# Optimization experiments

Hardware: AMD Instinct MI355X
Metric: run time of the kernel (lower is better)

## Reference

```python
import jax, jax.numpy as jnp
from jax import lax
import numpy as np

D_MODEL = 1024
BATCH = 16
SEQ = 4096
DEPTH = 4

GRID_W = 64
N_EVEN = (DEPTH + 1) // 2
N_ODD = DEPTH // 2
REC_HEAD_DIM = 128
A_WIDTH = D_MODEL // 2
A_HEADS = A_WIDTH // REC_HEAD_DIM
A_DK = REC_HEAD_DIM
A_KEY = A_HEADS * A_DK
B_WIDTH = D_MODEL - A_WIDTH
B_HEADS = B_WIDTH // REC_HEAD_DIM
B_DH = REC_HEAD_DIM
MIX_WIDTH = A_WIDTH + B_WIDTH
_IN_SIZES = (A_KEY, A_KEY, A_KEY, A_WIDTH, A_WIDTH,
             B_WIDTH, B_WIDTH, B_WIDTH, B_WIDTH, 4 * B_HEADS)
IN_COLS = 3 * A_KEY + 2 * A_WIDTH + 4 * B_WIDTH + 4 * B_HEADS
CHUNK = 64
CONV_W = 5
NA_DH = 32
NA_HEADS = D_MODEL // NA_DH
WIN_R = 8
WIN_C = 16
COL_BLOCK = 16
COL_BAND = COL_BLOCK + WIN_C
FFN_HIDDEN = -(-8 * D_MODEL // (3 * 256)) * 256
ALPHA = (2.0 * DEPTH) ** 0.25
BETA = (8.0 * DEPTH) ** -0.25
LN_EPS = 1e-5
GN_EPS = 1e-6
NEG_BIG = -1e30
LB_FLOOR = 1e-30


def _heads(t, n_heads):
    b, s, _ = t.shape
    return t.reshape(b, s, n_heads, -1).transpose(0, 2, 1, 3)


def _merge(t):
    b, n, s, d = t.shape
    return t.transpose(0, 2, 1, 3).reshape(b, s, n * d)


def _to_chunks(t):
    b, h, s = t.shape[:3]
    return jnp.moveaxis(t.reshape(b, h, s // CHUNK, CHUNK, *t.shape[3:]), 2, 0)


def _from_chunks(t):
    t = jnp.moveaxis(t, 0, 2)
    return t.reshape(t.shape[0], t.shape[1], -1, *t.shape[4:])


def _flip(t):
    return jnp.flip(t, axis=2)


def _bidirectional(scan_fn, fwd_args, bwd_args):
    return scan_fn(*fwd_args) + _flip(scan_fn(*[_flip(a) for a in bwd_args]))


def _hgrn2_scan(q, k, v, log_f):
    bsz, nh, _, dk = q.shape
    dv = v.shape[-1]
    mask = jnp.tril(jnp.ones((CHUNK, CHUNK), bool))[:, :, None]

    def step(state, xs):
        qc, kc, vc, lfc = xs
        b = jnp.cumsum(lfc, axis=2)
        rel = b[:, :, :, None, :] - b[:, :, None, :, :]
        decay = jnp.exp(jnp.where(mask, rel, NEG_BIG))
        scores = jnp.einsum('bhtd,bhsd,bhtsd->bhts', qc, kc, decay)
        o = (jnp.einsum('bhts,bhsv->bhtv', scores, vc)
             + jnp.einsum('bhtd,bhdv->bhtv', qc * jnp.exp(b), state))
        b_last = b[:, :, -1:, :]
        state = (jnp.exp(b_last[:, :, 0, :])[..., None] * state
                 + jnp.einsum('bhsd,bhsv->bhdv', kc * jnp.exp(b_last - b), vc))
        return state, o

    s0 = jnp.zeros((bsz, nh, dk, dv), jnp.float32)
    _, o = lax.scan(step, s0, (_to_chunks(q), _to_chunks(k), _to_chunks(v), _to_chunks(log_f)))
    return _from_chunks(o)


def _mlstm_scan(q, k, v, log_i, log_f):
    bsz, nh, _, dh = q.shape
    mask = jnp.tril(jnp.ones((CHUNK, CHUNK), bool))

    def step(carry, xs):
        c_st, n_st, m_st = carry
        qc, kc, vc, ic, fc = xs
        b = jnp.cumsum(fc, axis=-1)
        d_intra = jnp.where(mask, b[..., :, None] - b[..., None, :] + ic[..., None, :], NEG_BIG)
        d_inter = b + m_st[..., None]
        m_t = jnp.maximum(d_inter, jnp.max(d_intra, axis=-1))
        w_intra = jnp.exp(d_intra - m_t[..., None])
        w_inter = jnp.exp(d_inter - m_t)
        qk = jnp.einsum('bhtd,bhsd->bhts', qc, kc) * w_intra
        num = (jnp.einsum('bhts,bhsv->bhtv', qk, vc)
               + w_inter[..., None] * jnp.einsum('bhtd,bhdv->bhtv', qc, c_st))
        den = jnp.sum(qk, axis=-1) + w_inter * jnp.einsum('bhtd,bhd->bht', qc, n_st)
        h = num / jnp.maximum(jnp.abs(den), jnp.exp(-m_t))[..., None]
        b_last = b[..., -1]
        g = b_last[..., None] - b + ic
        m_new = jnp.maximum(b_last + m_st, jnp.max(g, axis=-1))
        w_old = jnp.exp(b_last + m_st - m_new)
        w_s = jnp.exp(g - m_new[..., None])
        c_st = w_old[..., None, None] * c_st + jnp.einsum('bhs,bhsd,bhsv->bhdv', w_s, kc, vc)
        n_st = w_old[..., None] * n_st + jnp.einsum('bhs,bhsd->bhd', w_s, kc)
        return (c_st, n_st, m_new), h

    carry0 = (jnp.zeros((bsz, nh, dh, dh), jnp.float32),
              jnp.zeros((bsz, nh, dh), jnp.float32),
              jnp.zeros((bsz, nh), jnp.float32))
    _, h = lax.scan(step, carry0, (_to_chunks(q), _to_chunks(k), _to_chunks(v),
                                   _to_chunks(log_i), _to_chunks(log_f)))
    return _from_chunks(h)


def _centred_dwconv(t, w):
    pad = CONV_W // 2
    s = t.shape[1]
    tp = jnp.pad(t, ((0, 0), (pad, pad), (0, 0)))
    out = tp[:, 0:s] * w[0]
    for j in range(1, CONV_W):
        out = out + tp[:, j:j + s] * w[j]
    return out


def _even_mixer(x, w_in, gate_bias, lb_fwd, lb_bwd, conv_w, gn_a, gn_b, w_out):
    f32 = jnp.float32
    proj = x @ w_in
    (aq, af_f, af_b, ai, ag, bq, bk, bv, bo, bg) = jnp.split(
        proj, np.cumsum(_IN_SIZES)[:-1].tolist(), axis=-1)

    q_a = _heads(aq, A_HEADS).astype(f32)
    v_a = _heads(ai, A_HEADS).astype(f32)

    def log_forget(z, lb):
        lb = lb.reshape(A_HEADS, 1, A_DK)
        return jnp.logaddexp(jnp.log(jnp.maximum(lb, LB_FLOOR)), jnp.log1p(-lb)
                             + jax.nn.log_sigmoid(_heads(z, A_HEADS).astype(f32)))

    lf_f = log_forget(af_f, lb_fwd)
    lf_b = log_forget(af_b, lb_bwd)
    o_a = _bidirectional(_hgrn2_scan, (q_a, -jnp.expm1(lf_f), v_a, lf_f),
                         (q_a, -jnp.expm1(lf_b), v_a, lf_b))
    o_a = o_a * lax.rsqrt(jnp.mean(jnp.square(o_a), -1, keepdims=True) + GN_EPS)
    o_a = _merge(o_a) * gn_a * jax.nn.silu(ag.astype(f32))

    qk = jax.nn.silu(_centred_dwconv(jnp.concatenate([bq, bk], -1), conv_w))
    q_b = _heads(qk[..., :B_WIDTH], B_HEADS).astype(f32)
    k_b = _heads(qk[..., B_WIDTH:], B_HEADS).astype(f32) * (B_DH ** -0.5)
    v_b = _heads(bv, B_HEADS).astype(f32)
    gates = (bg + gate_bias).astype(f32)
    gates = gates.reshape(gates.shape[0], gates.shape[1], 4, B_HEADS).transpose(2, 0, 3, 1)
    li_f, li_b = gates[0], gates[1]
    lfm_f, lfm_b = jax.nn.log_sigmoid(gates[2]), jax.nn.log_sigmoid(gates[3])
    h_b = _bidirectional(_mlstm_scan, (q_b, k_b, v_b, li_f, lfm_f),
                         (q_b, k_b, v_b, li_b, lfm_b))
    mu = jnp.mean(h_b, -1, keepdims=True)
    h_b = (h_b - mu) * lax.rsqrt(jnp.mean(jnp.square(h_b - mu), -1, keepdims=True) + GN_EPS)
    h_b = _merge(h_b) * gn_b * jax.nn.sigmoid(bo.astype(f32))

    return jnp.concatenate([o_a, h_b], -1).astype(x.dtype) @ w_out


def _neighbourhood_attention(x, w_qkv, rpb, w_out):
    bsz, seq, _ = x.shape
    rows = seq // GRID_W
    wr = min(WIN_R, rows)
    qkv = (x @ w_qkv).reshape(bsz, rows, GRID_W, 3, NA_HEADS, NA_DH)
    qkv = qkv.transpose(3, 0, 4, 1, 2, 5)
    q, k, v = qkv[0] * (NA_DH ** -0.5), qkv[1], qkv[2]

    n_cb = GRID_W // COL_BLOCK
    qcol = np.arange(GRID_W).reshape(n_cb, COL_BLOCK)
    c0 = np.clip(qcol - WIN_C // 2, 0, GRID_W - WIN_C)
    band = np.clip(c0[:, 0], 0, GRID_W - COL_BAND)[:, None] + np.arange(COL_BAND)
    col_valid = (band[:, None, :] >= c0[:, :, None]) & (band[:, None, :] < c0[:, :, None] + WIN_C)
    col_idx = np.clip(band[:, None, :] - qcol[:, :, None] + WIN_C - 1, 0, 2 * WIN_C - 2)
    valid = jnp.asarray(col_valid)[:, :, None, :]
    rpb_c = rpb.astype(jnp.float32)[:, :, col_idx]

    def one_row(r):
        r0 = jnp.clip(r - wr // 2, 0, rows - wr)
        kr = lax.dynamic_slice_in_dim(k, r0, wr, axis=2)[:, :, :, band]
        vr = lax.dynamic_slice_in_dim(v, r0, wr, axis=2)[:, :, :, band]
        qr = lax.dynamic_index_in_dim(q, r, axis=2, keepdims=False)
        qr = qr.reshape(bsz, NA_HEADS, n_cb, COL_BLOCK, NA_DH)
        row_idx = r0 + jnp.arange(wr) - r + WIN_R - 1
        bias = jnp.take(rpb_c, row_idx, axis=1).transpose(0, 2, 3, 1, 4)
        s = jnp.einsum('bhnqd,bhrnkd->bhnqrk', qr, kr).astype(jnp.float32) + bias
        s = jnp.where(valid, s, NEG_BIG).reshape(bsz, NA_HEADS, n_cb, COL_BLOCK, wr * COL_BAND)
        p = jax.nn.softmax(s, axis=-1).reshape(bsz, NA_HEADS, n_cb, COL_BLOCK, wr, COL_BAND)
        o = jnp.einsum('bhnqrk,bhrnkd->bhnqd', p.astype(v.dtype), vr)
        return o.reshape(bsz, NA_HEADS, GRID_W, NA_DH)

    o = lax.map(one_row, jnp.arange(rows))
    o = o.transpose(1, 0, 3, 2, 4).reshape(bsz, seq, D_MODEL)
    return o @ w_out


def _layer_norm(t, g, b):
    t32 = t.astype(jnp.float32)
    mu = jnp.mean(t32, -1, keepdims=True)
    var = jnp.mean(jnp.square(t32 - mu), -1, keepdims=True)
    return ((t32 - mu) * lax.rsqrt(var + LN_EPS) * g + b).astype(t.dtype)


def _swiglu(t, wg, wu, wd):
    return (jax.nn.silu(t @ wg) * (t @ wu)) @ wd


def setup_inputs(seed: int = 0) -> dict:
    key = jax.random.key(seed)
    ks = jax.random.split(key, 20)
    f32 = jnp.float32

    def nrm(k, shape, scale):
        return jax.random.normal(k, shape, f32) * scale

    x = nrm(ks[0], (BATCH, SEQ, D_MODEL), 1.0)
    w_in_even = nrm(ks[1], (N_EVEN, D_MODEL, IN_COLS), D_MODEL ** -0.5)
    f_bias = jnp.tile(jnp.linspace(3.0, 6.0, B_HEADS, dtype=f32), 2)
    gate_bias_even = jnp.concatenate(
        [nrm(ks[2], (N_EVEN, 2 * B_HEADS), 0.1),
         f_bias + nrm(ks[3], (N_EVEN, 2 * B_HEADS), 0.1)], axis=-1)
    lb_raw = nrm(ks[4], (2, N_EVEN, A_KEY), 0.5)
    conv_qk = nrm(ks[5], (N_EVEN, CONV_W, 2 * B_WIDTH), CONV_W ** -0.5)
    gn_hgrn = 1.0 + nrm(ks[6], (N_EVEN, A_WIDTH), 0.02)
    gn_mlstm = 1.0 + nrm(ks[7], (N_EVEN, B_WIDTH), 0.02)
    w_out_even = nrm(ks[8], (N_EVEN, MIX_WIDTH, D_MODEL), BETA * MIX_WIDTH ** -0.5)
    w_qkv_odd = nrm(ks[9], (N_ODD, D_MODEL, 3 * D_MODEL), D_MODEL ** -0.5)
    rpb_odd = nrm(ks[10], (N_ODD, NA_HEADS, 2 * WIN_R - 1, 2 * WIN_C - 1), 0.05)
    w_out_odd = nrm(ks[11], (N_ODD, D_MODEL, D_MODEL), BETA * D_MODEL ** -0.5)
    ln_mix_g = 1.0 + nrm(ks[12], (DEPTH, D_MODEL), 0.02)
    ln_mix_b = nrm(ks[13], (DEPTH, D_MODEL), 0.02)
    ln_ffn_g = 1.0 + nrm(ks[14], (DEPTH, D_MODEL), 0.02)
    ln_ffn_b = nrm(ks[15], (DEPTH, D_MODEL), 0.02)
    w_ffn_gate = nrm(ks[16], (DEPTH, D_MODEL, FFN_HIDDEN), D_MODEL ** -0.5)
    w_ffn_up = nrm(ks[17], (DEPTH, D_MODEL, FFN_HIDDEN), D_MODEL ** -0.5)
    w_ffn_down = nrm(ks[18], (DEPTH, FFN_HIDDEN, D_MODEL), BETA * FFN_HIDDEN ** -0.5)
    return {"x": x, "w_in_even": w_in_even, "gate_bias_even": gate_bias_even,
            "lb_raw": lb_raw, "conv_qk": conv_qk, "gn_hgrn": gn_hgrn, "gn_mlstm": gn_mlstm,
            "w_out_even": w_out_even, "w_qkv_odd": w_qkv_odd, "rpb_odd": rpb_odd,
            "w_out_odd": w_out_odd, "ln_mix_g": ln_mix_g, "ln_mix_b": ln_mix_b,
# ... rest of the reference not shown
```

## Files before the change

kernel.hip:

```cpp
#include <hip/hip_runtime.h>
#include <hip/hip_cooperative_groups.h>
#include <cstdio>
#include <cstdint>
namespace cg = cooperative_groups;

#define LAS __attribute__((address_space(3)))
typedef unsigned short bf16_t;
typedef short bf16x8 __attribute__((ext_vector_type(8)));
typedef float f32x4 __attribute__((ext_vector_type(4)));
typedef unsigned u32x4 __attribute__((ext_vector_type(4)));
typedef unsigned u32x2 __attribute__((ext_vector_type(2)));
typedef short s16x4 __attribute__((ext_vector_type(4)));

constexpr int SEQ = 4096, DM = 1024, NTOK = 65536, NPANEL = 256;
constexpr int INC = 4624, INP = 4864, QKVN = 3072, FF = 2816, GUN = 5632;
constexpr int C_AQ = 0, C_AFF = 512, C_AFB = 1024, C_AI = 1536, C_AG = 2048, C_BQ = 2560, C_BK = 3072, C_BV = 3584, C_BO = 4096, C_BG = 4608;
constexpr float ALPHA = 1.681792830507429f;
constexpr float LN_EPS = 1e-5f, GN_EPS = 1e-6f;
constexpr size_t W_IN_ELEMS = (size_t)INP * DM, W_OUT_ELEMS = (size_t)DM * DM, W_GU_ELEMS = (size_t)GUN * DM, W_D_ELEMS = (size_t)DM * FF;
constexpr size_t OFF_WOUT = W_IN_ELEMS, OFF_WGU = OFF_WOUT + W_OUT_ELEMS, OFF_WD = OFF_WGU + W_GU_ELEMS, LAYER_W_ELEMS = OFF_WD + W_D_ELEMS;
constexpr size_t WS_WT = 0, WS_HB = WS_WT + 4 * LAYER_W_ELEMS * 2, WS_PROJ = WS_HB + (size_t)NTOK * DM * 2, WS_MIX = WS_PROJ + (size_t)NTOK * INP * 2, WS_END = WS_MIX + (size_t)NTOK * DM * 2;
constexpr size_t WS_BAR = WS_END, WS_TOTAL = WS_BAR + 16384;
constexpr int LDS_BYTES = 131072 + 16;

struct Params {
    const float* in[18];
    float* out;
    unsigned char* ws;
};

typedef float f32x2 __attribute__((ext_vector_type(2)));
typedef __bf16 bf16x2v __attribute__((ext_vector_type(2)));
__device__ __forceinline__ unsigned pk2(float lo, float hi) { const f32x2 f = {lo, hi}; const bf16x2v b = __builtin_convertvector(f, bf16x2v); return __builtin_bit_cast(unsigned, b); }
__device__ __forceinline__ float bf_lo(unsigned u) { return __uint_as_float(u << 16); }
__device__ __forceinline__ float bf_hi(unsigned u) { return __uint_as_float(u & 0xffff0000u); }
typedef _Float16 f16x2v __attribute__((ext_vector_type(2)));
__device__ __forceinline__ unsigned pkh2(float lo, float hi) { const f32x2 f = {lo, hi}; const f16x2v h = __builtin_convertvector(f, f16x2v); return __builtin_bit_cast(unsigned, h); }
__device__ __forceinline__ float h_lo(unsigned u) { const f16x2v h = __builtin_bit_cast(f16x2v, u); return (float)h[0]; }
__device__ __forceinline__ float h_hi(unsigned u) { const f16x2v h = __builtin_bit_cast(f16x2v, u); return (float)h[1]; }
__device__ __forceinline__ float bf1(bf16_t b) { return __uint_as_float(((unsigned)b) << 16); }
__device__ __forceinline__ float logf_(float x) { return __builtin_amdgcn_logf(x) * 0.6931471805599453f; }
__device__ __forceinline__ float exp2f_(float x) { return __builtin_amdgcn_exp2f(x); }
__device__ __forceinline__ float log2f_(float x) { return __builtin_amdgcn_logf(x); }
__device__ __forceinline__ float rcpf_(float x) { return __builtin_amdgcn_rcpf(x); }
__device__ __forceinline__ float sigmoidf_(float x) { return rcpf_(1.0f + __expf(-x)); }
__device__ __forceinline__ float siluf_(float x) { return x * rcpf_(1.0f + __expf(-x)); }
__device__ __forceinline__ int lane_id() { int l; asm volatile("v_mbcnt_lo_u32_b32 %0, -1, 0\n\tv_mbcnt_hi_u32_b32 %0, -1, %0" : "=v"(l)); return l; }
__device__ __forceinline__ int tid_fresh(int wv) { int t = wv * 64 + lane_id(); asm volatile("" : "+v"(t)); return t; }
__device__ __forceinline__ float wave_sum(float v) {
#pragma unroll
    for (int o = 1; o < 64; o <<= 1) v += __shfl_xor(v, o);
    return v;
}

namespace pg8 {
constexpr int BM = 256, BK = 64, HALF = 128, HTB = HALF * BK * 2, NXCD = 8, WGM = 8;
__device__ __forceinline__ int lds_byte(int r, int c) { const int st = (r >> 4) * 2 + (c >> 5), rr = r & 15, cc = c & 31, ob = rr * 64 + cc * 2; return st * 1024 + (ob ^ (((ob >> 9) & 1) << 5)); }
__device__ __forceinline__ void stage_rc(int b, int& R, int& C) { const int st = b / 1024, sb = b % 1024, swz = sb ^ (((sb >> 9) & 1) << 5); R = (st >> 1) * 16 + swz / 64; C = (st & 1) * 32 + (swz % 64) / 2; }
__device__ __forceinline__ int perm32(int rho) { const int n = rho >> 4, i = rho & 15; return 8 * (i >> 2) + 4 * n + (i & 3); }
struct Unit { int pm, pn; };
struct Gemm { const bf16_t* A; const bf16_t* Bt; int M, N, K; };
struct StaticOrder {
    int nM, nN, nwg, G, c;
    __device__ void init(int M, int N, int G_, int c_) { nM = M / BM; nN = N / BM; nwg = nM * nN; G = G_; c = c_; }
    __device__ bool next(int i, Unit& u) const {
        const long L = (long)i * G + c; if (L >= nwg) return false;
        int wgid = (int)L; { const int q = nwg / NXCD, r = nwg % NXCD, xcd = wgid % NXCD, off = wgid / NXCD; wgid = (xcd < r ? xcd * (q + 1) : r * (q + 1) + (xcd - r) * q) + off; }
        const int nig = WGM * nN, gid = wgid / nig, fm = gid * WGM, gsz = (nM - fm) < WGM ? (nM - fm) : WGM;
        u.pm = fm + ((wgid % nig) % gsz); u.pn = (wgid % nig) / gsz; return true;
    }
};
struct PanelOrder {
    int pm, nN;
    __device__ bool next(int i, Unit& u) const { if (i >= nN) return false; u.pm = pm; u.pn = i; return true; }
};
struct EpiStoreBf16 {
// ... 205 lines not shown
        for (int q = 0; q < 4; ++q) if (i + q * stride < n4) { u32x2 o; o.x = pk2(v[q][0], v[q][1]); o.y = pk2(v[q][2], v[q][3]); hb2[i + q * stride] = o; u32x2 r; r.x = pkh2(v[q][0], v[q][1]); r.y = pkh2(v[q][2], v[q][3]); r2[i + q * stride] = r; }
    }
}

__device__ __forceinline__ void ln_panel(const unsigned short* Y, float* OUT, bf16_t* HB, unsigned short* R16, const float* gam, const float* bet, int pm, const bool last, const int wv) {
    const int tid = tid_fresh(wv), wave = tid >> 6, lane = tid & 63;
    f32x4 gv[4], bv[4];
#pragma unroll
    for (int j = 0; j < 4; ++j) { gv[j] = ((const f32x4*)gam)[lane + 64 * j]; bv[j] = ((const f32x4*)bet)[lane + 64 * j]; }
#pragma unroll 1
    for (int rg = 0; rg < 4; ++rg) { const size_t row0 = (size_t)pm * 256 + wave * 32 + rg * 8;
        u32x2 raw[8][4];
#pragma unroll
        for (int q = 0; q < 8; ++q)
#pragma unroll
            for (int j = 0; j < 4; ++j) raw[q][j] = ((const u32x2*)(Y + (row0 + q) * DM))[lane + 64 * j];
#pragma unroll
        for (int q = 0; q < 8; ++q) {
            f32x4 v[4]; float s = 0.f;
#pragma unroll
            for (int j = 0; j < 4; ++j) { v[j] = (f32x4){h_lo(raw[q][j].x), h_hi(raw[q][j].x), h_lo(raw[q][j].y), h_hi(raw[q][j].y)}; s += (v[j][0] + v[j][1]) + (v[j][2] + v[j][3]); }
            const float mean = wave_sum(s) * (1.f / DM); float s2 = 0.f;
#pragma unroll
            for (int j = 0; j < 4; ++j) { v[j] = v[j] - mean; s2 += (v[j][0] * v[j][0] + v[j][1] * v[j][1]) + (v[j][2] * v[j][2] + v[j][3] * v[j][3]); }
            const float rstd = 1.0f / sqrtf(wave_sum(s2) * (1.f / DM) + LN_EPS);
            f32x4* xr = (f32x4*)(OUT + (row0 + q) * DM) + lane; u32x2* o8 = (u32x2*)(HB + (row0 + q) * DM) + lane; u32x2* r8 = (u32x2*)(R16 + (row0 + q) * DM) + lane;
#pragma unroll
            for (int j = 0; j < 4; ++j) { const f32x4 y = v[j] * rstd * gv[j] + bv[j];
                if (last) xr[64 * j] = y;
                else { u32x2 o; o.x = pk2(y[0], y[1]); o.y = pk2(y[2], y[3]); o8[64 * j] = o; u32x2 r; r.x = pkh2(y[0], y[1]); r.y = pkh2(y[2], y[3]); r8[64 * j] = r; } }
        }
    }
}
__device__ __forceinline__ void gemm_ln_phase(LAS unsigned char* lds, const bf16_t* A, const bf16_t* Bt, int K, unsigned short* Y, float* OUT, bf16_t* HB, unsigned short* R16, const float* gam, const float* bet, const bool last, const int wv) {
    for (int pm = blockIdx.x; pm < NPANEL; pm += gridDim.x) {
        pg8::PanelOrder S; S.pm = pm; S.nN = 4;
        pg8::EpiResid E; E.Y = Y; E.R = last ? (const unsigned short*)HB : (const unsigned short*)R16; E.alpha = ALPHA; E.res_bf16 = last;
        pg8::Gemm g; g.A = A; g.Bt = Bt; g.M = NTOK; g.N = DM; g.K = K;
        pg8::gemm_phase(lds, g, S, E, wv);
        __syncthreads();
        ln_panel(Y, OUT, HB, R16, gam, bet, pm, last, wv);
        __syncthreads();
    }
}

__device__ __forceinline__ void conv_phase(const Params& p, int j, const int wv) {
    const bf16_t* proj = (const bf16_t*)(p.ws + WS_PROJ); bf16_t* mix = (bf16_t*)(p.ws + WS_MIX);
    const float* cw = p.in[4] + (size_t)j * 5 * DM;
    const size_t total = (size_t)NTOK * 128, stride = (size_t)gridDim.x * 512;
    const int tid = tid_fresh(wv);
    const int c = (tid & 127) * 8;
    f32x4 w0[5], w1[5];
#pragma unroll
    for (int jj = 0; jj < 5; ++jj) { w0[jj] = *(const f32x4*)(cw + jj * DM + c); w1[jj] = *(const f32x4*)(cw + jj * DM + c + 4); }
    const float sc = (c >= 512) ? 0.08838834764831845f : 1.0f;
    for (size_t idx = (size_t)blockIdx.x * 512 + tid; idx < total; idx += 2 * stride) {
        u32x4 xv[2][5];
#pragma unroll
        for (int q = 0; q < 2; ++q) { const size_t id = idx + q * stride; const int tok = (int)(id >> 7), t = tok & (SEQ - 1);
#pragma unroll
            for (int jj = 0; jj < 5; ++jj) { const int tt = t + jj - 2;
                xv[q][jj] = (id < total && tt >= 0 && tt < SEQ) ? *(const u32x4*)(proj + (size_t)(tok + jj - 2) * INP + C_BQ + c) : (u32x4){0u, 0u, 0u, 0u}; } }
#pragma unroll
        for (int q = 0; q < 2; ++q) { const size_t id = idx + q * stride; if (id >= total) break; const int tok = (int)(id >> 7);
            float a[8];
#pragma unroll
            for (int i = 0; i < 8; ++i) a[i] = 0.f;
#pragma unroll
// ... 13 lines not shown
    constexpr int BUF = (32 * RS * 2 + 32 * RT * 2) * 2 + 512;
    bf16_t* proj = (bf16_t*)(p.ws + WS_PROJ); const bf16_t* mix = (const bf16_t*)(p.ws + WS_MIX);
    const size_t rowbase = (size_t)b * SEQ;
    const int zc = (dir ? C_AFB : C_AFF) + h * 128;
    const int ocol = ML ? ((dir ? C_BK : C_BQ) + h * 128) : zc;
    if (wv >= 4) {
        const int gtid = tid_fresh(wv) - 256, dp = gtid >> 2, tq = gtid & 3, d = 2 * dp, vs_s = gtid >> 4, vs_c = (gtid & 15) * 8;
        float lb[2] = {0.f, 0.f}, oml[2] = {1.f, 1.f}, bi = 0.f, bff = 0.f;
        if (ML) { bi = p.in[2][j * 16 + dir * 4 + h]; bff = p.in[2][j * 16 + (2 + dir) * 4 + h]; }
        else if (j != 0) {
#pragma unroll
            for (int e = 0; e < 2; ++e) { const float r0 = p.in[3][dir * 1024 + h * 128 + d + e], r1 = p.in[3][dir * 1024 + 512 + h * 128 + d + e]; oml[e] = rcpf_(1.0f + __expf(r1 - r0)); lb[e] = 1.0f - oml[e]; } }
        unsigned pq[8], pg[8]; bf16_t pgi[8], pgf[8]; u32x4 pv0, pv1;
        const unsigned lrow = (unsigned)(dir ? (24 - tq * 8) : tq * 8), lrowv = (unsigned)(dir ? (15 - vs_s) : vs_s);
        const unsigned lq = ML ? (lrow * DM + h * 128 + d) * 2u : (lrow * INP + C_AQ + h * 128 + d) * 2u;
        const unsigned lg = ML ? (lrow * DM + 512 + h * 128 + d) * 2u : (lrow * INP + zc + d) * 2u;
        const unsigned lgi = (lrow * INP + C_BG + dir * 4 + h) * 2u, lgf = (lrow * INP + C_BG + (2 + dir) * 4 + h) * 2u;
        const unsigned lv = (lrowv * INP + (ML ? C_BV : C_AI) + h * 128 + vs_c) * 2u;
        const char* gproj = (const char*)proj; const char* gmix = (const char*)mix;
#define SCAN_LOAD(c) do { \
        _Pragma("unroll") for (int i = 0; i < 8; ++i) { const size_t urow = rowbase + (size_t)(dir ? (SEQ - 32 - (c) * 32 + 7 - i) : ((c) * 32 + i)); \
            if (ML) { pq[i] = *(const unsigned*)(gmix + urow * (DM * 2) + lq); pg[i] = *(const unsigned*)(gmix + urow * (DM * 2) + lg); \
                      pgi[i] = *(const bf16_t*)(gproj + urow * (INP * 2) + lgi); pgf[i] = *(const bf16_t*)(gproj + urow * (INP * 2) + lgf); } \
            else { pq[i] = *(const unsigned*)(gproj + urow * (INP * 2) + lq); pg[i] = *(const unsigned*)(gproj + urow * (INP * 2) + lg); } } \
        { const size_t u0 = rowbase + (size_t)(dir ? (SEQ - 32 - (c) * 32 + 16) : ((c) * 32)), u1 = rowbase + (size_t)(dir ? (SEQ - 32 - (c) * 32) : ((c) * 32 + 16)); \
          pv0 = *(const u32x4*)(gproj + u0 * (INP * 2) + lv); pv1 = *(const u32x4*)(gproj + u1 * (INP * 2) + lv); } } while (0)
        float kk[2][8], qv[2][8], liv[8], cs[2][8], run[2];
#define SCAN_GATE_A(c) do { \
        LAS bf16_t* Vs = (LAS bf16_t*)(lds + ((c) & 1) * BUF) + 64 * RS + 32 * RT; \
        *(LAS u32x4*)(Vs + vs_s * RT + vs_c) = pv0; *(LAS u32x4*)(Vs + (vs_s + 16) * RT + vs_c) = pv1; \
        run[0] = 0.f; run[1] = 0.f; \
        _Pragma("unroll") for (int i = 0; i < 8; ++i) { \
            float lfs = 0.f; \
            if (ML) { liv[i] = (bf1(pgi[i]) + bi) * 1.4426950408889634f; const float x = (bf1(pgf[i]) + bff) * 1.4426950408889634f; lfs = fminf(x, 0.f) - log2f_(1.0f + exp2f_(-fabsf(x))); } else liv[i] = 0.f; \
            _Pragma("unroll") for (int e = 0; e < 2; ++e) { \
                qv[e][i] = e ? bf_hi(pq[i]) : bf_lo(pq[i]); const float gval = e ? bf_hi(pg[i]) : bf_lo(pg[i]); float lf; \
                if (ML) { kk[e][i] = gval; lf = lfs; } \
                else { const float z = gval; const float ex = __expf(-fabsf(z)), r = rcpf_(1.0f + ex); const float sg = (z >= 0.f) ? r : ex * r, sgm = (z >= 0.f) ? ex * r : r; \
                    kk[e][i] = oml[e] * sgm; \
                    lf = log2f_(lb[e] + oml[e] * sg); } \
                run[e] += lf; cs[e][i] = run[e]; } } } while (0)
#define SCAN_GATE_B(c) do { \
        LAS bf16_t* Qh = (LAS bf16_t*)(lds + ((c) & 1) * BUF); LAS bf16_t* Kh = Qh + 32 * RS; LAS bf16_t* Kt = Kh + 32 * RS; LAS float* dl = (LAS float*)(Kt + 64 * RT); \
        float prefix[2], blast[2], edl[2]; \
        _Pragma("unroll") for (int e = 0; e < 2; ++e) { const float x1 = __shfl_xor(run[e], 1), x2 = __shfl_xor(run[e], 2), x3 = __shfl_xor(run[e], 3); \
            prefix[e] = (tq == 0) ? 0.f : (tq == 1) ? x1 : (tq == 2) ? (x2 + x3) : (x1 + x2 + x3); blast[e] = (run[e] + x1) + (x2 + x3); edl[e] = exp2f_(blast[e]); } \
        _Pragma("unroll") for (int i = 0; i < 8; ++i) { const int t = tq * 8 + i; float qh[2], kh[2], kt[2]; \
            _Pragma("unroll") for (int e = 0; e < 2; ++e) { const float bt = prefix[e] + cs[e][i]; \
                qh[e] = qv[e][i] * exp2f_(bt); kh[e] = kk[e][i] * exp2f_(liv[i] - bt); kt[e] = kh[e] * edl[e]; } \
            *(LAS unsigned*)(Qh + t * RS + d) = pk2(qh[0], qh[1]); *(LAS unsigned*)(Kh + t * RS + d) = pk2(kh[0], kh[1]); *(LAS unsigned*)(Kt + t * RT + d) = pk2(kt[0], kt[1]); } \
        if (tq == 0) { dl[d] = edl[0]; dl[d + 1] = edl[1]; } } while (0)
#define SCAN_BAR() asm volatile("s_waitcnt lgkmcnt(0)\n\ts_barrier" ::: "memory")
        SCAN_LOAD(0);
        SCAN_GATE_A(0);
        SCAN_LOAD(1);
        SCAN_GATE_B(0);
        SCAN_BAR();
#pragma unroll 1
        for (int c = 0; c < NCH; ++c) {
            if (c + 1 < NCH) { SCAN_GATE_A(c + 1); { const int cn = (c + 2 < NCH) ? (c + 2) : (NCH - 1); SCAN_LOAD(cn); } SCAN_GATE_B(c + 1); }
            SCAN_BAR();
        }
#undef SCAN_LOAD
#undef SCAN_GATE_A
#undef SCAN_GATE_B
#undef SCAN_BAR
    } else {
        const int tid = tid_fresh(wv), wave = wv, lane = tid & 63, li = lane & 15, quad = lane >> 4;
        f32x4 Macc[2][8], nacc[8];
#pragma unroll
        for (int i = 0; i < 8; ++i) { Macc[0][i] = (f32x4){0.f, 0.f, 0.f, 0.f}; Macc[1][i] = (f32x4){0.f, 0.f, 0.f, 0.f}; nacc[i] = (f32x4){0.f, 0.f, 0.f, 0.f}; }
        union { bf16x8 v; unsigned u[4]; } ones; ones.u[0] = ones.u[1] = ones.u[2] = ones.u[3] = 0x3F803F80u;
        asm volatile("s_waitcnt lgkmcnt(0)\n\ts_barrier" ::: "memory");
#pragma unroll 1
        for (int c = 0; c < NCH; ++c) {
            const LAS bf16_t* Qh = (const LAS bf16_t*)(lds + (c & 1) * BUF); const LAS bf16_t* Kh = Qh + 32 * RS; const LAS bf16_t* Kt = Kh + 32 * RS; const LAS bf16_t* Vs = Kt + 32 * RT; const LAS float* dl = (const LAS float*)(Vs + 32 * RT);
            f32x4 at00 = {0.f, 0.f, 0.f, 0.f}, at01 = at00, at11 = at00;
#pragma unroll
            for (int ks = 0; ks < 4; ++ks) {
                const bf16x8 kf0 = *(const LAS bf16x8*)(Kh + li * RS + ks * 32 + quad * 8), kf1 = *(const LAS bf16x8*)(Kh + (16 + li) * RS + ks * 32 + quad * 8);
                const bf16x8 qf0 = *(const LAS bf16x8*)(Qh + li * RS + ks * 32 + quad * 8), qf1 = *(const LAS bf16x8*)(Qh + (16 + li) * RS + ks * 32 + quad * 8);
                at00 = __builtin_amdgcn_mfma_f32_16x16x32_bf16(kf0, qf0, at00, 0, 0, 0);
// ... 29 lines not shown
                    den0 = __builtin_amdgcn_mfma_f32_16x16x32_bf16(an.v, q0.v, den0, 0, 0, 0);
                    den1 = __builtin_amdgcn_mfma_f32_16x16x32_bf16(an.v, q1.v, den1, 0, 0, 0);
                }
            }
#pragma unroll
            for (int tt = 0; tt < 2; ++tt) { float inv = 1.0f;
                if (ML) { const f32x4 dn = tt ? den1 : den0; inv = rcpf_(fmaxf(fabsf(dn[0]), 1.0f)); }
                const int g = c * 32 + tt * 16 + li; const size_t row = rowbase + (dir ? (SEQ - 1 - g) : g);
#pragma unroll
                for (int ct = 0; ct < 2; ++ct) { const f32x4 o = ot[ct][tt] * inv; u32x2 w; w.x = pk2(o[0], o[1]); w.y = pk2(o[2], o[3]);
                    *(u32x2*)(proj + row * INP + ocol + 32 * wave + 16 * ct + quad * 4) = w; } }
#pragma unroll
            for (int rt = 0; rt < 8; ++rt) {
                const s16x4 k0 = __builtin_amdgcn_ds_read_tr16_b64_v4i16((LAS s16x4*)(Kt + (quad * 4 + (li >> 2)) * RT + rt * 16 + (li & 3) * 4));
                const s16x4 k1 = __builtin_amdgcn_ds_read_tr16_b64_v4i16((LAS s16x4*)(Kt + (16 + quad * 4 + (li >> 2)) * RT + rt * 16 + (li & 3) * 4));
                const bf16x8 ka = {k0[0], k0[1], k0[2], k0[3], k1[0], k1[1], k1[2], k1[3]};
                const f32x4 dlv = *(const LAS f32x4*)(dl + rt * 16 + quad * 4);
                Macc[0][rt] = __builtin_amdgcn_mfma_f32_16x16x32_bf16(ka, av[0], Macc[0][rt] * dlv, 0, 0, 0);
                Macc[1][rt] = __builtin_amdgcn_mfma_f32_16x16x32_bf16(ka, av[1], Macc[1][rt] * dlv, 0, 0, 0);
                if (ML) nacc[rt] = __builtin_amdgcn_mfma_f32_16x16x32_bf16(ka, ones.v, nacc[rt] * dlv, 0, 0, 0);
            }
            asm volatile("s_waitcnt lgkmcnt(0)\n\ts_barrier" ::: "memory");
        }
    }
    __syncthreads();
}
__device__ __forceinline__ void scan_phase(const Params& p, int j, LAS unsigned char* lds, const int wv) {
    for (int chain = blockIdx.x; chain < 256; chain += gridDim.x) {
        const int type = chain >> 7, rem = chain & 127, dir = rem & 1, h = (rem >> 1) & 3, b = rem >> 3;
        if (type == 0) chunk_scan<false>(p, j, b, h, dir, lds, wv); else chunk_scan<true>(p, j, b, h, dir, lds, wv);
    }
}

__device__ __forceinline__ void combine_phase(const Params& p, int j, const int wv) {
    const bf16_t* proj = (const bf16_t*)(p.ws + WS_PROJ); bf16_t* mix = (bf16_t*)(p.ws + WS_MIX);
    const int tid = tid_fresh(wv), wave = tid >> 6, lane = tid & 63;
    const int isB = lane >> 5, cc = (lane & 31) * 16;
    const int c1 = isB ? C_BQ : C_AFF, c2 = isB ? C_BK : C_AFB, c3 = isB ? C_BO : C_AG;
    const float* gn = (isB ? p.in[6] : p.in[5]) + (size_t)j * 512 + cc;
    float gnv[16];
#pragma unroll
    for (int i = 0; i < 16; ++i) gnv[i] = gn[i];
    const int tstride = gridDim.x * 8;
    for (int tok0 = blockIdx.x * 8 + wave; tok0 < NTOK; tok0 += 2 * tstride) {
        u32x4 x1a[2], x1b[2], x2a[2], x2b[2], ga[2], gb[2];
#pragma unroll
        for (int q = 0; q < 2; ++q) { const int tok = min(tok0 + q * tstride, NTOK - 1); const bf16_t* rp = proj + (size_t)tok * INP;
            x1a[q] = *(const u32x4*)(rp + c1 + cc); x1b[q] = *(const u32x4*)(rp + c1 + cc + 8);
            x2a[q] = *(const u32x4*)(rp + c2 + cc); x2b[q] = *(const u32x4*)(rp + c2 + cc + 8);
            ga[q] = *(const u32x4*)(rp + c3 + cc); gb[q] = *(const u32x4*)(rp + c3 + cc + 8); }
#pragma unroll
        for (int q = 0; q < 2; ++q) { const int tok = tok0 + q * tstride;
            float s[16], g[16];
            const unsigned x1w[8] = {x1a[q].x, x1a[q].y, x1a[q].z, x1a[q].w, x1b[q].x, x1b[q].y, x1b[q].z, x1b[q].w};
            const unsigned x2w[8] = {x2a[q].x, x2a[q].y, x2a[q].z, x2a[q].w, x2b[q].x, x2b[q].y, x2b[q].z, x2b[q].w};
            const unsigned gw[8] = {ga[q].x, ga[q].y, ga[q].z, ga[q].w, gb[q].x, gb[q].y, gb[q].z, gb[q].w};
#pragma unroll
            for (int i = 0; i < 8; ++i) { s[2 * i] = bf_lo(x1w[i]) + bf_lo(x2w[i]); s[2 * i + 1] = bf_hi(x1w[i]) + bf_hi(x2w[i]); g[2 * i] = bf_lo(gw[i]); g[2 * i + 1] = bf_hi(gw[i]); }
            float sum = 0.f;
#pragma unroll
            for (int i = 0; i < 16; ++i) sum += s[i];
            sum += __shfl_xor(sum, 1); sum += __shfl_xor(sum, 2); sum += __shfl_xor(sum, 4);
            const float mu = isB ? sum * (1.f / 128.f) : 0.f;
            float sq = 0.f;
#pragma unroll
            for (int i = 0; i < 16; ++i) { s[i] -= mu; sq += s[i] * s[i]; }
            sq += __shfl_xor(sq, 1); sq += __shfl_xor(sq, 2); sq += __shfl_xor(sq, 4);
            const float rs = __builtin_amdgcn_rsqf(sq * (1.f / 128.f) + GN_EPS);
            float o[16];
#pragma unroll
            for (int i = 0; i < 16; ++i) { const float act = isB ? sigmoidf_(g[i]) : siluf_(g[i]); o[i] = s[i] * rs * gnv[i] * act; }
            u32x4 oa, ob; oa.x = pk2(o[0], o[1]); oa.y = pk2(o[2], o[3]); oa.z = pk2(o[4], o[5]); oa.w = pk2(o[6], o[7]);
            ob.x = pk2(o[8], o[9]); ob.y = pk2(o[10], o[11]); ob.z = pk2(o[12], o[13]); ob.w = pk2(o[14], o[15]);
            if (tok < NTOK) { bf16_t* op = mix + (size_t)tok * DM + isB * 512 + cc; *(u32x4*)op = oa; *(u32x4*)(op + 8) = ob; }
        }
    }
}

__device__ __forceinline__ void na_phase(const Params& p, int j, LAS unsigned char* lds, const int wv) {
    const char* gq = (const char*)(p.ws + WS_PROJ); char* gm = (char*)(p.ws + WS_MIX);
    const float* rpb = p.in[9] + (size_t)j * 32 * 15 * 31;
    const int wave = wv;
    LAS bf16_t* Vs = (LAS bf16_t*)(lds + wave * 16384);
    const int NGW = gridDim.x * 8;
    constexpr size_t TOKB = (size_t)QKVN * 2;
    for (int gw = blockIdx.x * 8 + wave; gw < 2048; gw += NGW) {
        int lane = (int)__builtin_amdgcn_mbcnt_hi(~0u, __builtin_amdgcn_mbcnt_lo(~0u, 0u)); asm volatile("" : "+v"(lane));
        const int li = lane & 15, quad = lane >> 4;
        const int combo = gw & 127, head = combo >> 2, n = combo & 3, b = gw >> 7;
        const int band0 = (n == 0) ? 0 : (n == 1) ? 8 : (n == 2) ? 24 : 32;
        const int qc = n * 16 + li, c0q = min(max(qc - 8, 0), 48);
        const unsigned klane = (unsigned)((li * QKVN + DM + head * 32 + quad * 8) * 2);
        const unsigned vlane = (unsigned)(((lane >> 2) * QKVN + 2 * DM + head * 32 + (lane & 3) * 8) * 2);
        const size_t qadj = (size_t)n * 16 * TOKB - (size_t)DM * 2;
        const unsigned olane = (unsigned)((qc * DM + head * 32 + quad * 4) * 2);
        int cur_dr = 99;
        unsigned biasp[16][2];
#pragma unroll
        for (int t = 0; t < 16; ++t) { biasp[t][0] = 0u; biasp[t][1] = 0u; }
        bf16x8 qf, kf[16];
        { const size_t bt0 = (size_t)b * SEQ + band0;
          qf = *(const bf16x8*)((uintptr_t)gq + ((size_t)b * SEQ * TOKB + qadj) + klane);
#pragma unroll
          for (int t = 0; t < 16; ++t) kf[t] = *(const bf16x8*)(gq + (bt0 + (t >> 1) * 64 + (t & 1) * 16) * TOKB + klane);
#pragma unroll
          for (int it = 0; it < 16; ++it)
              __builtin_amdgcn_global_load_lds((const unsigned*)(gq + (bt0 + (it >> 1) * 64 + (it & 1) * 16) * TOKB + vlane), (LAS unsigned*)(Vs + it * 512), 16, 0, 0); }
        int rot = 0;
#pragma unroll 1
        for (int r = 0; r < 64; ++r) {
            const int r0 = min(max(r - 4, 0), 56), dr = r0 - r;
            if (dr != cur_dr) {
#pragma unroll
                for (int t = 0; t < 16; ++t) { float bv[4];
#pragma unroll
                    for (int jj = 0; jj < 4; ++jj) { const int kc = band0 + (t & 1) * 16 + quad * 4 + jj; const bool valid = (kc >= c0q) && (kc < c0q + 16);
                        const int ri = dr + (t >> 1) + 7, ci = kc - qc + 15;
                        bv[jj] = valid ? rpb[(head * 15 + ri) * 31 + ci] : -1e30f; }
                    biasp[t][0] = pk2(bv[0] * 1.4426950408889634f, bv[1] * 1.4426950408889634f); biasp[t][1] = pk2(bv[2] * 1.4426950408889634f, bv[3] * 1.4426950408889634f);
                    if ((t & 3) == 3) __builtin_amdgcn_sched_barrier(0); }
                cur_dr = dr;
            }
            const size_t rowtok = (size_t)b * SEQ + (size_t)r * 64;
            const bool has_next = (r + 1 < 64);
            const bool slide = has_next && (min(max(r + 1 - 4, 0), 56) != r0);
            const size_t new_tok = (size_t)b * SEQ + (size_t)(r0 + 8) * 64 + band0;
            f32x4 st[16];
#pragma unroll
            for (int t = 0; t < 16; ++t) st[t] = __builtin_amdgcn_mfma_f32_16x16x32_bf16(kf[t], qf, (f32x4){0.f, 0.f, 0.f, 0.f}, 0, 0, 0);
            if (has_next) qf = *(const bf16x8*)((uintptr_t)gq + ((rowtok + 64) * TOKB + qadj) + klane);
            if (slide) {
#pragma unroll
                for (int t = 0; t < 14; ++t) kf[t] = kf[t + 2];
                kf[14] = *(const bf16x8*)(gq + new_tok * TOKB + klane);
                kf[15] = *(const bf16x8*)(gq + (new_tok + 16) * TOKB + klane);
            }
            f32x2 sv[16][2]; float mx = -3e38f;
#pragma unroll
            for (int t = 0; t < 16; ++t)
#pragma unroll
                for (int hh = 0; hh < 2; ++hh) { const unsigned bw = biasp[t][hh]; const f32x2 bb = {bf_lo(bw), bf_hi(bw)}; const f32x2 a2 = {st[t][2 * hh], st[t][2 * hh + 1]};
                    sv[t][hh] = a2 * (0.17677669529663687f * 1.4426950408889634f) + bb; }
#pragma unroll
            for (int t = 0; t < 16; ++t) { mx = fmaxf(fmaxf(mx, sv[t][0][0]), sv[t][0][1]); mx = fmaxf(fmaxf(mx, sv[t][1][0]), sv[t][1][1]); }
            mx = fmaxf(mx, __shfl_xor(mx, 16)); mx = fmaxf(mx, __shfl_xor(mx, 32));
            f32x2 l2 = {0.f, 0.f}; const f32x2 nmx = {-mx, -mx};
#pragma unroll
            for (int t = 0; t < 16; ++t)
#pragma unroll
                for (int hh = 0; hh < 2; ++hh) { const f32x2 dlt = sv[t][hh] + nmx; f32x2 pj; pj[0] = exp2f_(dlt[0]); pj[1] = exp2f_(dlt[1]); sv[t][hh] = pj; l2 = l2 + pj; }
            float l = l2[0] + l2[1];
            l += __shfl_xor(l, 16); l += __shfl_xor(l, 32);
            if (slide) asm volatile("s_waitcnt vmcnt(3)" ::: "memory"); else if (has_next) asm volatile("s_waitcnt vmcnt(1)" ::: "memory"); else asm volatile("s_waitcnt vmcnt(0)" ::: "memory");
            f32x4 ot[2] = {(f32x4){0.f, 0.f, 0.f, 0.f}, (f32x4){0.f, 0.f, 0.f, 0.f}};
#pragma unroll
            for (int ks = 0; ks < 8; ++ks) {
                union { bf16x8 v; unsigned u[4]; } pb;
                pb.u[0] = pk2(sv[2 * ks][0][0], sv[2 * ks][0][1]); pb.u[1] = pk2(sv[2 * ks][1][0], sv[2 * ks][1][1]);
                pb.u[2] = pk2(sv[2 * ks + 1][0][0], sv[2 * ks + 1][0][1]); pb.u[3] = pk2(sv[2 * ks + 1][1][0], sv[2 * ks + 1][1][1]);
                const int slot = (ks + rot) & 7;
                const LAS bf16_t* vrow = Vs + (slot * 32 + quad * 4 + (li >> 2)) * 32 + (li & 3) * 4;
#pragma unroll
                for (int mt = 0; mt < 2; ++mt) {
                    const s16x4 a0 = __builtin_amdgcn_ds_read_tr16_b64_v4i16((LAS s16x4*)(vrow + mt * 16));
                    const s16x4 a1 = __builtin_amdgcn_ds_read_tr16_b64_v4i16((LAS s16x4*)(vrow + 16 * 32 + mt * 16));
                    const bf16x8 av = {a0[0], a0[1], a0[2], a0[3], a1[0], a1[1], a1[2], a1[3]};
                    ot[mt] = __builtin_amdgcn_mfma_f32_16x16x32_bf16(av, pb.v, ot[mt], 0, 0, 0);
                }
                if (ks & 1) __builtin_amdgcn_sched_barrier(0);
            }
            asm volatile("s_waitcnt lgkmcnt(0)" ::: "memory");
            const float inv = rcpf_(l);
#pragma unroll
            for (int mt = 0; mt < 2; ++mt) { u32x2 w; w.x = pk2(ot[mt][0] * inv, ot[mt][1] * inv); w.y = pk2(ot[mt][2] * inv, ot[mt][3] * inv);
                *(u32x2*)(gm + rowtok * (DM * 2) + olane + mt * 32) = w; }
            if (slide) {
#pragma unroll
                for (int hf = 0; hf < 2; ++hf)
                    __builtin_amdgcn_global_load_lds((const unsigned*)(gq + (new_tok + hf * 16) * TOKB + vlane), (LAS unsigned*)(Vs + (rot * 2 + hf) * 512), 16, 0, 0);
                rot = (rot + 1) & 7;
            }
        }
        asm volatile("s_waitcnt vmcnt(0)" ::: "memory");
    }
}

#define XB_TMO      128
#define XB_XCNT(j)  (256  + 64 * (j))
#define XB_XSUB(j)  (1280 + 64 * (j))
#define XB_XGEN(j)  (2304 + 64 * (j))
#define XB_TOP      3328
#define XB_TOPGEN   3392
// ... 50 lines not shown
        }
    }
    __syncthreads();
}

__global__ void __launch_bounds__(512, 2) mega_fwd(Params p) {
    extern __shared__ __attribute__((aligned(16))) unsigned char shm[];
    LAS unsigned char* lds = (LAS unsigned char*)shm;
    cg::grid_group grid = cg::this_grid();
    bf16_t* WT = (bf16_t*)(p.ws + WS_WT); bf16_t* HB = (bf16_t*)(p.ws + WS_HB); bf16_t* PROJ = (bf16_t*)(p.ws + WS_PROJ); bf16_t* MIX = (bf16_t*)(p.ws + WS_MIX);
    unsigned short* R16 = (unsigned short*)((char*)p.out + (size_t)NTOK * DM * 2);
    const int wv = __builtin_amdgcn_readfirstlane((int)(threadIdx.x >> 6));
    volatile LAS unsigned* xbst = (volatile LAS unsigned*)(lds + 131072);
    if (wv == 0 && lane_id() == 0) { xbst[0] = 0u; xbst[1] = 0u; xbst[2] = 0u; xbst[3] = 0u; }
    __syncthreads();
    const XcdBarrier xb = xcd_barrier_post((unsigned*)(p.ws + WS_BAR), xbst, wv);
    p0_phase(p, lds, wv);
    grid.sync();
    for (int l = 0; l < 4; ++l) {
        const int j = l >> 1; const bool even = (l & 1) == 0; const bf16_t* wl = WT + (size_t)l * LAYER_W_ELEMS;
        {
            const int N = even ? INP : QKVN;
            pg8::StaticOrder S; S.init(NTOK, N, (int)gridDim.x, (int)blockIdx.x);
            pg8::EpiStoreBf16 E; E.O = PROJ; E.ldc = N;
            pg8::Gemm g; g.A = HB; g.Bt = wl; g.M = NTOK; g.N = N; g.K = DM;
            pg8::gemm_phase(lds, g, S, E, wv);
        }
        xcd_barrier(xb);
        if (even) {
            conv_phase(p, j, wv);
            xcd_barrier(xb);
            scan_phase(p, j, lds, wv);
            xcd_barrier(xb);
            combine_phase(p, j, wv);
        } else {
            na_phase(p, j, lds, wv);
        }
        xcd_barrier(xb);
        gemm_ln_phase(lds, MIX, wl + OFF_WOUT, DM, (unsigned short*)p.out, p.out, HB, R16, p.in[11] + l * DM, p.in[12] + l * DM, false, wv);
        xcd_barrier(xb);
        {
            pg8::StaticOrder S; S.init(NTOK, GUN, (int)gridDim.x, (int)blockIdx.x);
            pg8::EpiSwiglu E; E.O = PROJ; E.ldc = FF;
            pg8::Gemm g; g.A = HB; g.Bt = wl + OFF_WGU; g.M = NTOK; g.N = GUN; g.K = DM;
            pg8::gemm_phase(lds, g, S, E, wv);
        }
        xcd_barrier(xb);
        gemm_ln_phase(lds, PROJ, wl + OFF_WD, FF, (unsigned short*)MIX, p.out, HB, R16, p.in[13] + l * DM, p.in[14] + l * DM, l == 3, wv);
        xcd_barrier(xb);
    }
}

extern "C" void kernel_launch(void* const* d_in, const int* in_sizes, int n_in, void* d_out, int out_size, void* d_ws, size_t ws_size, hipStream_t stream) {
    static int grid_blocks = 0;
    if (grid_blocks == 0) {
        if (n_in != 18 || out_size != NTOK * DM || ws_size < WS_TOTAL) { fprintf(stderr, "kernel_launch: unexpected problem (n_in %d out %d ws %zu need %zu)\n", n_in, out_size, ws_size, (size_t)WS_TOTAL); grid_blocks = -1; return; }
        int dev = 0, cus = 0, per_cu = 0;
        hipGetDevice(&dev);
        hipDeviceGetAttribute(&cus, hipDeviceAttributeMultiprocessorCount, dev);
        if (hipFuncSetAttribute((const void*)mega_fwd, hipFuncAttributeMaxDynamicSharedMemorySize, LDS_BYTES) != hipSuccess) { fprintf(stderr, "kernel_launch: hipFuncSetAttribute failed\n"); }
        if (hipOccupancyMaxActiveBlocksPerMultiprocessor(&per_cu, (const void*)mega_fwd, 512, LDS_BYTES) != hipSuccess || per_cu < 1) { fprintf(stderr, "kernel_launch: occupancy query gives %d\n", per_cu); per_cu = 1; }
        (void)hipGetLastError();
        grid_blocks = cus * per_cu;
    }
    if (grid_blocks < 0) return;
    if (hipMemsetAsync((char*)d_ws + WS_BAR, 0, XCD_BAR_WORDS * 4, stream) != hipSuccess) { fprintf(stderr, "kernel_launch: memset of barrier words failed\n"); return; }
    Params p{};
    for (int i = 0; i < 18; ++i) p.in[i] = (const float*)d_in[i];
    p.out = (float*)d_out; p.ws = (unsigned char*)d_ws;
    void* args[] = {&p};
    hipError_t e = hipLaunchCooperativeKernel((const void*)mega_fwd, dim3(grid_blocks), dim3(512), args, LDS_BYTES, stream);
    if (e != hipSuccess) fprintf(stderr, "cooperative launch failed: %s (grid %d)\n", hipGetErrorString(e), grid_blocks);
}
```

Before: 9.694 ms.

## Fuse combine phase into output-projection GEMM panels and switch exp2 to natural exp

The separate combine phase and its grid barrier are removed. Each workgroup now computes the combined group-norm/gate output for its own 256-token panel just before running the output-projection GEMM on that panel, which keeps the data local and saves one global barrier per even layer. Separately, the exp2/log2 formulation with pre-scaling by log2(e) in the scan gates and neighbourhood-attention softmax is replaced by __expf/logf and plain scale factors, which drops the f32x2 score buffer. The fused version risks serialising combine work in front of each panel's GEMM, and __expf may compile to an extra multiply.

```diff
diff --git a/kernel.hip b/kernel.hip
--- a/kernel.hip
+++ b/kernel.hip
@@ -40,8 +40,6 @@
 __device__ __forceinline__ float h_hi(unsigned u) { const f16x2v h = __builtin_bit_cast(f16x2v, u); return (float)h[1]; }
 __device__ __forceinline__ float bf1(bf16_t b) { return __uint_as_float(((unsigned)b) << 16); }
 __device__ __forceinline__ float logf_(float x) { return __builtin_amdgcn_logf(x) * 0.6931471805599453f; }
-__device__ __forceinline__ float exp2f_(float x) { return __builtin_amdgcn_exp2f(x); }
-__device__ __forceinline__ float log2f_(float x) { return __builtin_amdgcn_logf(x); }
 __device__ __forceinline__ float rcpf_(float x) { return __builtin_amdgcn_rcpf(x); }
 __device__ __forceinline__ float sigmoidf_(float x) { return rcpf_(1.0f + __expf(-x)); }
 __device__ __forceinline__ float siluf_(float x) { return x * rcpf_(1.0f + __expf(-x)); }
@@ -313,8 +311,15 @@
         }
     }
 }
-__device__ __forceinline__ void gemm_ln_phase(LAS unsigned char* lds, const bf16_t* A, const bf16_t* Bt, int K, unsigned short* Y, float* OUT, bf16_t* HB, unsigned short* R16, const float* gam, const float* bet, const bool last, const int wv) {
+__device__ __forceinline__ void combine_range(const Params& p, int j, const int wv, const int first, const int end, const int tstride);
+__device__ __forceinline__ void gemm_ln_phase(LAS unsigned char* lds, const bf16_t* A, const bf16_t* Bt, int K, unsigned short* Y, float* OUT, bf16_t* HB, unsigned short* R16, const float* gam, const float* bet, const bool last, const int wv, const Params& p, const int cmb) {
     for (int pm = blockIdx.x; pm < NPANEL; pm += gridDim.x) {
+        if (cmb >= 0) {
+            combine_range(p, cmb, wv, pm * 256, pm * 256 + 256, 8);
+            __syncthreads();
+            __builtin_amdgcn_fence(__ATOMIC_ACQUIRE, "agent");
+            asm volatile("s_waitcnt vmcnt(0)" ::: "memory");
+        }
         pg8::PanelOrder S; S.pm = pm; S.nN = 4;
         pg8::EpiResid E; E.Y = Y; E.R = last ? (const unsigned short*)HB : (const unsigned short*)R16; E.alpha = ALPHA; E.res_bf16 = last;
         pg8::Gemm g; g.A = A; g.Bt = Bt; g.M = NTOK; g.N = DM; g.K = K;
@@ -394,22 +399,22 @@
         run[0] = 0.f; run[1] = 0.f; \
         _Pragma("unroll") for (int i = 0; i < 8; ++i) { \
             float lfs = 0.f; \
-            if (ML) { liv[i] = (bf1(pgi[i]) + bi) * 1.4426950408889634f; const float x = (bf1(pgf[i]) + bff) * 1.4426950408889634f; lfs = fminf(x, 0.f) - log2f_(1.0f + exp2f_(-fabsf(x))); } else liv[i] = 0.f; \
+            if (ML) { liv[i] = bf1(pgi[i]) + bi; const float x = bf1(pgf[i]) + bff; lfs = fminf(x, 0.f) - logf_(1.0f + __expf(-fabsf(x))); } else liv[i] = 0.f; \
             _Pragma("unroll") for (int e = 0; e < 2; ++e) { \
                 qv[e][i] = e ? bf_hi(pq[i]) : bf_lo(pq[i]); const float gval = e ? bf_hi(pg[i]) : bf_lo(pg[i]); float lf; \
                 if (ML) { kk[e][i] = gval; lf = lfs; } \
                 else { const float z = gval; const float ex = __expf(-fabsf(z)), r = rcpf_(1.0f + ex); const float sg = (z >= 0.f) ? r : ex * r, sgm = (z >= 0.f) ? ex * r : r; \
                     kk[e][i] = oml[e] * sgm; \
-                    lf = log2f_(lb[e] + oml[e] * sg); } \
+                    lf = logf_(lb[e] + oml[e] * sg); } \
                 run[e] += lf; cs[e][i] = run[e]; } } } while (0)
 #define SCAN_GATE_B(c) do { \
         LAS bf16_t* Qh = (LAS bf16_t*)(lds + ((c) & 1) * BUF); LAS bf16_t* Kh = Qh + 32 * RS; LAS bf16_t* Kt = Kh + 32 * RS; LAS float* dl = (LAS float*)(Kt + 64 * RT); \
         float prefix[2], blast[2], edl[2]; \
         _Pragma("unroll") for (int e = 0; e < 2; ++e) { const float x1 = __shfl_xor(run[e], 1), x2 = __shfl_xor(run[e], 2), x3 = __shfl_xor(run[e], 3); \
-            prefix[e] = (tq == 0) ? 0.f : (tq == 1) ? x1 : (tq == 2) ? (x2 + x3) : (x1 + x2 + x3); blast[e] = (run[e] + x1) + (x2 + x3); edl[e] = exp2f_(blast[e]); } \
+            prefix[e] = (tq == 0) ? 0.f : (tq == 1) ? x1 : (tq == 2) ? (x2 + x3) : (x1 + x2 + x3); blast[e] = (run[e] + x1) + (x2 + x3); edl[e] = __expf(blast[e]); } \
         _Pragma("unroll") for (int i = 0; i < 8; ++i) { const int t = tq * 8 + i; float qh[2], kh[2], kt[2]; \
             _Pragma("unroll") for (int e = 0; e < 2; ++e) { const float bt = prefix[e] + cs[e][i]; \
-                qh[e] = qv[e][i] * exp2f_(bt); kh[e] = kk[e][i] * exp2f_(liv[i] - bt); kt[e] = kh[e] * edl[e]; } \
+                qh[e] = qv[e][i] * __expf(bt); kh[e] = kk[e][i] * __expf(liv[i] - bt); kt[e] = kh[e] * edl[e]; } \
             *(LAS unsigned*)(Qh + t * RS + d) = pk2(qh[0], qh[1]); *(LAS unsigned*)(Kh + t * RS + d) = pk2(kh[0], kh[1]); *(LAS unsigned*)(Kt + t * RT + d) = pk2(kt[0], kt[1]); } \
         if (tq == 0) { dl[d] = edl[0]; dl[d + 1] = edl[1]; } } while (0)
 #define SCAN_BAR() asm volatile("s_waitcnt lgkmcnt(0)\n\ts_barrier" ::: "memory")
@@ -505,7 +510,7 @@
     }
 }
 
-__device__ __forceinline__ void combine_phase(const Params& p, int j, const int wv) {
+__device__ __forceinline__ void combine_range(const Params& p, int j, const int wv, const int first, const int end, const int tstride) {
     const bf16_t* proj = (const bf16_t*)(p.ws + WS_PROJ); bf16_t* mix = (bf16_t*)(p.ws + WS_MIX);
     const int tid = tid_fresh(wv), wave = tid >> 6, lane = tid & 63;
     const int isB = lane >> 5, cc = (lane & 31) * 16;
@@ -514,11 +519,10 @@
     float gnv[16];
 #pragma unroll
     for (int i = 0; i < 16; ++i) gnv[i] = gn[i];
-    const int tstride = gridDim.x * 8;
-    for (int tok0 = blockIdx.x * 8 + wave; tok0 < NTOK; tok0 += 2 * tstride) {
+    for (int tok0 = first + wave; tok0 < end; tok0 += 2 * tstride) {
         u32x4 x1a[2], x1b[2], x2a[2], x2b[2], ga[2], gb[2];
 #pragma unroll
-        for (int q = 0; q < 2; ++q) { const int tok = min(tok0 + q * tstride, NTOK - 1); const bf16_t* rp = proj + (size_t)tok * INP;
+        for (int q = 0; q < 2; ++q) { const int tok = min(tok0 + q * tstride, end - 1); const bf16_t* rp = proj + (size_t)tok * INP;
             x1a[q] = *(const u32x4*)(rp + c1 + cc); x1b[q] = *(const u32x4*)(rp + c1 + cc + 8);
             x2a[q] = *(const u32x4*)(rp + c2 + cc); x2b[q] = *(const u32x4*)(rp + c2 + cc + 8);
             ga[q] = *(const u32x4*)(rp + c3 + cc); gb[q] = *(const u32x4*)(rp + c3 + cc + 8); }
@@ -545,7 +549,7 @@
             for (int i = 0; i < 16; ++i) { const float act = isB ? sigmoidf_(g[i]) : siluf_(g[i]); o[i] = s[i] * rs * gnv[i] * act; }
             u32x4 oa, ob; oa.x = pk2(o[0], o[1]); oa.y = pk2(o[2], o[3]); oa.z = pk2(o[4], o[5]); oa.w = pk2(o[6], o[7]);
             ob.x = pk2(o[8], o[9]); ob.y = pk2(o[10], o[11]); ob.z = pk2(o[12], o[13]); ob.w = pk2(o[14], o[15]);
-            if (tok < NTOK) { bf16_t* op = mix + (size_t)tok * DM + isB * 512 + cc; *(u32x4*)op = oa; *(u32x4*)(op + 8) = ob; }
+            if (tok < end) { bf16_t* op = mix + (size_t)tok * DM + isB * 512 + cc; *(u32x4*)op = oa; *(u32x4*)(op + 8) = ob; }
         }
     }
 }
@@ -590,7 +594,7 @@
                     for (int jj = 0; jj < 4; ++jj) { const int kc = band0 + (t & 1) * 16 + quad * 4 + jj; const bool valid = (kc >= c0q) && (kc < c0q + 16);
                         const int ri = dr + (t >> 1) + 7, ci = kc - qc + 15;
                         bv[jj] = valid ? rpb[(head * 15 + ri) * 31 + ci] : -1e30f; }
-                    biasp[t][0] = pk2(bv[0] * 1.4426950408889634f, bv[1] * 1.4426950408889634f); biasp[t][1] = pk2(bv[2] * 1.4426950408889634f, bv[3] * 1.4426950408889634f);
+                    biasp[t][0] = pk2(bv[0], bv[1]); biasp[t][1] = pk2(bv[2], bv[3]);
                     if ((t & 3) == 3) __builtin_amdgcn_sched_barrier(0); }
                 cur_dr = dr;
             }
@@ -608,29 +612,25 @@
                 kf[14] = *(const bf16x8*)(gq + new_tok * TOKB + klane);
                 kf[15] = *(const bf16x8*)(gq + (new_tok + 16) * TOKB + klane);
             }
-            f32x2 sv[16][2]; float mx = -3e38f;
+            float mx = -3e38f;
 #pragma unroll
             for (int t = 0; t < 16; ++t)
 #pragma unroll
-                for (int hh = 0; hh < 2; ++hh) { const unsigned bw = biasp[t][hh]; const f32x2 bb = {bf_lo(bw), bf_hi(bw)}; const f32x2 a2 = {st[t][2 * hh], st[t][2 * hh + 1]};
-                    sv[t][hh] = a2 * (0.17677669529663687f * 1.4426950408889634f) + bb; }
-#pragma unroll
-            for (int t = 0; t < 16; ++t) { mx = fmaxf(fmaxf(mx, sv[t][0][0]), sv[t][0][1]); mx = fmaxf(fmaxf(mx, sv[t][1][0]), sv[t][1][1]); }
+                for (int jj = 0; jj < 4; ++jj) { const unsigned bw = biasp[t][jj >> 1]; const float bb = (jj & 1) ? bf_hi(bw) : bf_lo(bw); st[t][jj] = fmaf(st[t][jj], 0.17677669529663687f, bb); mx = fmaxf(mx, st[t][jj]); }
             mx = fmaxf(mx, __shfl_xor(mx, 16)); mx = fmaxf(mx, __shfl_xor(mx, 32));
-            f32x2 l2 = {0.f, 0.f}; const f32x2 nmx = {-mx, -mx};
+            float l = 0.f;
 #pragma unroll
             for (int t = 0; t < 16; ++t)
 #pragma unroll
-                for (int hh = 0; hh < 2; ++hh) { const f32x2 dlt = sv[t][hh] + nmx; f32x2 pj; pj[0] = exp2f_(dlt[0]); pj[1] = exp2f_(dlt[1]); sv[t][hh] = pj; l2 = l2 + pj; }
-            float l = l2[0] + l2[1];
+                for (int jj = 0; jj < 4; ++jj) { const float pj = __expf(st[t][jj] - mx); st[t][jj] = pj; l += pj; }
             l += __shfl_xor(l, 16); l += __shfl_xor(l, 32);
             if (slide) asm volatile("s_waitcnt vmcnt(3)" ::: "memory"); else if (has_next) asm volatile("s_waitcnt vmcnt(1)" ::: "memory"); else asm volatile("s_waitcnt vmcnt(0)" ::: "memory");
             f32x4 ot[2] = {(f32x4){0.f, 0.f, 0.f, 0.f}, (f32x4){0.f, 0.f, 0.f, 0.f}};
 #pragma unroll
             for (int ks = 0; ks < 8; ++ks) {
                 union { bf16x8 v; unsigned u[4]; } pb;
-                pb.u[0] = pk2(sv[2 * ks][0][0], sv[2 * ks][0][1]); pb.u[1] = pk2(sv[2 * ks][1][0], sv[2 * ks][1][1]);
-                pb.u[2] = pk2(sv[2 * ks + 1][0][0], sv[2 * ks + 1][0][1]); pb.u[3] = pk2(sv[2 * ks + 1][1][0], sv[2 * ks + 1][1][1]);
+                pb.u[0] = pk2(st[2 * ks][0], st[2 * ks][1]); pb.u[1] = pk2(st[2 * ks][2], st[2 * ks][3]);
+                pb.u[2] = pk2(st[2 * ks + 1][0], st[2 * ks + 1][1]); pb.u[3] = pk2(st[2 * ks + 1][2], st[2 * ks + 1][3]);
                 const int slot = (ks + rot) & 7;
                 const LAS bf16_t* vrow = Vs + (slot * 32 + quad * 4 + (li >> 2)) * 32 + (li & 3) * 4;
 #pragma unroll
@@ -747,12 +747,11 @@
             xcd_barrier(xb);
             scan_phase(p, j, lds, wv);
             xcd_barrier(xb);
-            combine_phase(p, j, wv);
         } else {
             na_phase(p, j, lds, wv);
-        }
-        xcd_barrier(xb);
-        gemm_ln_phase(lds, MIX, wl + OFF_WOUT, DM, (unsigned short*)p.out, p.out, HB, R16, p.in[11] + l * DM, p.in[12] + l * DM, false, wv);
+            xcd_barrier(xb);
+        }
+        gemm_ln_phase(lds, MIX, wl + OFF_WOUT, DM, (unsigned short*)p.out, p.out, HB, R16, p.in[11] + l * DM, p.in[12] + l * DM, false, wv, p, even ? j : -1);
         xcd_barrier(xb);
         {
             pg8::StaticOrder S; S.init(NTOK, GUN, (int)gridDim.x, (int)blockIdx.x);
@@ -761,7 +760,7 @@
             pg8::gemm_phase(lds, g, S, E, wv);
         }
         xcd_barrier(xb);
-        gemm_ln_phase(lds, PROJ, wl + OFF_WD, FF, (unsigned short*)MIX, p.out, HB, R16, p.in[13] + l * DM, p.in[14] + l * DM, l == 3, wv);
+        gemm_ln_phase(lds, PROJ, wl + OFF_WD, FF, (unsigned short*)MIX, p.out, HB, R16, p.in[13] + l * DM, p.in[14] + l * DM, l == 3, wv, p, -1);
         xcd_barrier(xb);
     }
 }
```

After: 9.597 ms. Within noise of the previous version (-1.0%).
